# Performance work log

Measured on AMD Instinct MI355X. Metric: run time of the kernel, lower is better.

## Reference

```python
import math
import jax, jax.numpy as jnp
from jax import lax

D_MODEL = 1024
BATCH = 8
SEQ = 2048
DEPTH = 1
DEC_BATCH = 16
DEC_SEQ = 32
PAST_LEN = 2048

CHUNK = 64
SSM_WIDTH = D_MODEL // 2
SSM_P = 16
SSM_G = SSM_WIDTH // SSM_P
SSM_N = 64
HEAD_DIM = 64
N_Q_HEADS = (D_MODEL - SSM_WIDTH) // HEAD_DIM
N_KV_HEADS = 2
KV_REP = N_Q_HEADS // N_KV_HEADS
ATTN_WIDTH = N_Q_HEADS * HEAD_DIM
KV_WIDTH = N_KV_HEADS * HEAD_DIM
WINDOW = 128
WIN_CHUNKS = WINDOW // CHUNK
MIX_WIDTH = SSM_WIDTH + ATTN_WIDTH
IN_WIDTH = SSM_WIDTH + ATTN_WIDTH + 2 * KV_WIDTH
D_FF = 2816
CONV_W = 3
RMS_EPS = 1e-6
ATTN_SCALE = HEAD_DIM ** -0.5


def _rmsnorm(x, g):
    xf = x.astype(jnp.float32)
    xf = xf * lax.rsqrt(jnp.mean(xf * xf, axis=-1, keepdims=True) + RMS_EPS)
    return (xf * g.astype(jnp.float32)).astype(x.dtype)


def _ssm_combine(e1, e2):
    ar1, ai1, br1, bi1 = e1
    ar2, ai2, br2, bi2 = e2
    ar = ar2 * ar1 - ai2 * ai1
    ai = ar2 * ai1 + ai2 * ar1
    br = ar2 * br1 - ai2 * bi1 + br2
    bi = ar2 * bi1 + ai2 * br1 + bi2
    return (ar, ai, br, bi)


def _s5(u, h0_re, h0_im, a_re, a_im, log_dt, b_re, b_im, c_re, c_im, d):
    f32 = jnp.float32
    bsz, L, _ = u.shape
    ug = u.astype(f32).reshape(bsz, L, SSM_G, SSM_P)
    a_re, a_im = a_re.astype(f32), a_im.astype(f32)
    dt = jnp.exp(log_dt.astype(f32))[:, None]
    mag = jnp.exp(a_re * dt)
    abar_re, abar_im = mag * jnp.cos(a_im * dt), mag * jnp.sin(a_im * dt)
    nr, ni = abar_re - 1.0, abar_im
    den = a_re * a_re + a_im * a_im
    coef_re = (nr * a_re + ni * a_im) / den
    coef_im = (ni * a_re - nr * a_im) / den
    bu_re = jnp.einsum('blgp,gnp->blgn', ug, b_re.astype(f32))
    bu_im = jnp.einsum('blgp,gnp->blgn', ug, b_im.astype(f32))
    x_re = coef_re * bu_re - coef_im * bu_im
    x_im = coef_re * bu_im + coef_im * bu_re
    h0_re, h0_im = h0_re.astype(f32), h0_im.astype(f32)
    x_re = x_re.at[:, 0].add(abar_re * h0_re - abar_im * h0_im)
    x_im = x_im.at[:, 0].add(abar_re * h0_im + abar_im * h0_re)
    ar = jnp.broadcast_to(abar_re[None, None], (1, L, SSM_G, SSM_N))
    ai = jnp.broadcast_to(abar_im[None, None], (1, L, SSM_G, SSM_N))
    _, _, h_re, h_im = lax.associative_scan(_ssm_combine, (ar, ai, x_re, x_im), axis=1)
    y = (jnp.einsum('blgn,gpn->blgp', h_re, c_re.astype(f32))
         - jnp.einsum('blgn,gpn->blgp', h_im, c_im.astype(f32))
         + d.astype(f32) * ug)
    return y.reshape(bsz, L, SSM_WIDTH), h_re[:, -1], h_im[:, -1]


def _attend(qb, kb, vb, key_valid, sinks):
    s = jnp.einsum('bnqgrd,bnkgd->bngrqk', qb, kb).astype(jnp.float32) * ATTN_SCALE
    s = jnp.where(key_valid[None, :, None, None, None, :], s, -jnp.inf)
    sink = sinks.astype(jnp.float32).reshape(N_KV_HEADS, KV_REP)[None, None, :, :, None, None]
    m = jnp.maximum(jnp.max(s, axis=-1, keepdims=True), sink)
    p = jnp.exp(s - m)
    p = p / (jnp.sum(p, axis=-1, keepdims=True) + jnp.exp(sink - m))
    return jnp.einsum('bngrqk,bnkgd->bnqgrd', p.astype(vb.dtype), vb)


def _band(t, n_chunks):
    bsz = t.shape[0]
    tp = jnp.pad(t, ((0, 0), (WINDOW, 0), (0, 0), (0, 0)))
    tb = tp.reshape(bsz, n_chunks + WIN_CHUNKS, CHUNK, N_KV_HEADS, HEAD_DIM)
    return jnp.concatenate([tb[:, j:j + n_chunks] for j in range(WIN_CHUNKS + 1)], axis=2)


def _swa_prompt(q, k, v, sinks):
    bsz, L = q.shape[:2]
    n_chunks = L // CHUNK
    qb = q.reshape(bsz, n_chunks, CHUNK, N_KV_HEADS, KV_REP, HEAD_DIM)
    kb, vb = _band(k, n_chunks), _band(v, n_chunks)
    key_chunk = (jnp.arange(n_chunks)[:, None] - WIN_CHUNKS
                 + (jnp.arange((WIN_CHUNKS + 1) * CHUNK) // CHUNK)[None, :])
    o = _attend(qb, kb, vb, key_chunk >= 0, sinks)
    return o.reshape(bsz, L, ATTN_WIDTH)


def _swa_sample(q, k, v, cache_k, cache_v, sinks):
    bsz, L = q.shape[:2]
    kk = jnp.concatenate([cache_k.astype(k.dtype), k], axis=1)[:, None]
    vv = jnp.concatenate([cache_v.astype(v.dtype), v], axis=1)[:, None]
    qb = q[:, None]
    o = _attend(qb, kk, vv, jnp.ones((1, kk.shape[2]), bool), sinks)
    return o.reshape(bsz, L, ATTN_WIDTH)


def _conv_ffn(xn, conv_prev, w_act, w_up, conv_w, conv_b, w_down):
    L = xn.shape[1]
    a = xn @ w_act
    ap = jnp.concatenate([conv_prev.astype(a.dtype), a], axis=1)
    c = conv_b
    for j in range(CONV_W):
        c = c + conv_w[j] * ap[:, j:j + L]
    h = jax.nn.silu(c) * (xn @ w_up)
    return h @ w_down, ap[:, -(CONV_W - 1):]


def _layer(x, h0_re, h0_im, conv_prev, kv_cache, p):
    bsz, L, _ = x.shape
    xn = _rmsnorm(x, p['g_norm1'])
    z = xn @ p['w_in']
    u, q, k, v = jnp.split(z, [SSM_WIDTH, SSM_WIDTH + ATTN_WIDTH,
                               SSM_WIDTH + ATTN_WIDTH + KV_WIDTH], axis=-1)
    y_ssm, h_re, h_im = _s5(u, h0_re, h0_im, p['ssm_a_re'], p['ssm_a_im'], p['ssm_log_dt'],
                            p['ssm_b_re'], p['ssm_b_im'], p['ssm_c_re'], p['ssm_c_im'], p['ssm_d'])
    y_ssm = jax.nn.gelu(y_ssm.astype(x.dtype))
    y_ssm = y_ssm * jax.nn.sigmoid(y_ssm @ p['w_glu'] + p['b_glu'])
    q = q.reshape(bsz, L, N_KV_HEADS, KV_REP, HEAD_DIM)
    k = k.reshape(bsz, L, N_KV_HEADS, HEAD_DIM)
    v = v.reshape(bsz, L, N_KV_HEADS, HEAD_DIM)
    if kv_cache is None:
        y_attn = _swa_prompt(q, k, v, p['attn_sinks'])
        k_rows, v_rows = k[:, -WINDOW:], v[:, -WINDOW:]
    else:
        y_attn = _swa_sample(q, k, v, kv_cache[0], kv_cache[1], p['attn_sinks'])
        k_rows, v_rows = k, v
    mix = jnp.concatenate([_rmsnorm(y_ssm, p['g_ssm_out']),
                           _rmsnorm(y_attn, p['g_attn_out'])], axis=-1) @ p['w_o']
    x = x + mix
    f, conv_state = _conv_ffn(_rmsnorm(x, p['g_norm2']), conv_prev, p['w_ffn_act'], p['w_ffn_up'],
                              p['ffn_conv_w'], p['ffn_conv_b'], p['w_ffn_down'])
    x = x + f
    return x, (h_re, h_im, k_rows, v_rows, conv_state)


def setup_inputs(seed: int = 0) -> dict:
    key = jax.random.key(seed)
    ks = iter(jax.random.split(key, 40))
    f32 = jnp.float32

    def nrm(shape, scale):
        return scale * jax.random.normal(next(ks), shape, f32)

    w_cache = min(WINDOW, PAST_LEN)
    n_idx = jnp.arange(SSM_N, dtype=f32)
    return {
        'x_prompt': nrm((BATCH, SEQ, D_MODEL), 1.0),
        'x_sample': nrm((DEC_BATCH, DEC_SEQ, D_MODEL), 1.0),
        'state_ssm_re': nrm((DEPTH, DEC_BATCH, SSM_G, SSM_N), 0.5),
        'state_ssm_im': nrm((DEPTH, DEC_BATCH, SSM_G, SSM_N), 0.5),
        'cache_attn_k': nrm((DEPTH, DEC_BATCH, w_cache, N_KV_HEADS, HEAD_DIM), 1.0),
        'cache_attn_v': nrm((DEPTH, DEC_BATCH, w_cache, N_KV_HEADS, HEAD_DIM), 1.0),
        'state_ffn_conv': nrm((DEPTH, DEC_BATCH, CONV_W - 1, D_FF), 1.0),
        'g_norm1': 1.0 + nrm((DEPTH, D_MODEL), 0.01),
        'w_in': nrm((DEPTH, D_MODEL, IN_WIDTH), D_MODEL ** -0.5),
        'ssm_a_re': -0.5 + nrm((DEPTH, SSM_G, SSM_N), 0.01),
        'ssm_a_im': math.pi * n_idx + nrm((DEPTH, SSM_G, SSM_N), 0.01),
        'ssm_log_dt': jax.random.uniform(next(ks), (DEPTH, SSM_G), f32,
                                         math.log(1e-3), math.log(1e-1)),
        'ssm_b_re': nrm((DEPTH, SSM_G, SSM_N, SSM_P), (2 * SSM_P) ** -0.5),
        'ssm_b_im': nrm((DEPTH, SSM_G, SSM_N, SSM_P), (2 * SSM_P) ** -0.5),
        'ssm_c_re': nrm((DEPTH, SSM_G, SSM_P, SSM_N), (2 * SSM_N) ** -0.5),
        'ssm_c_im': nrm((DEPTH, SSM_G, SSM_P, SSM_N), (2 * SSM_N) ** -0.5),
        'ssm_d': nrm((DEPTH, SSM_G, SSM_P), 1.0),
        'w_glu': nrm((DEPTH, SSM_WIDTH, SSM_WIDTH), SSM_WIDTH ** -0.5),
        'b_glu': nrm((DEPTH, SSM_WIDTH), 0.01),
        'attn_sinks': nrm((DEPTH, N_Q_HEADS), 0.5),
        'g_ssm_out': 1.0 + nrm((DEPTH, SSM_WIDTH), 0.01),
        'g_attn_out': 1.0 + nrm((DEPTH, ATTN_WIDTH), 0.01),
        'w_o': nrm((DEPTH, MIX_WIDTH, D_MODEL), MIX_WIDTH ** -0.5),
        'g_norm2': 1.0 + nrm((DEPTH, D_MODEL), 0.01),
        'w_ffn_act': nrm((DEPTH, D_MODEL, D_FF), D_MODEL ** -0.5),
        'w_ffn_up': nrm((DEPTH, D_MODEL, D_FF), D_MODEL ** -0.5),
        'ffn_conv_w': nrm((DEPTH, CONV_W, D_FF), CONV_W ** -0.5),
        'ffn_conv_b': nrm((DEPTH, D_FF), 0.01),
        'w_ffn_down': nrm((DEPTH, D_FF, D_MODEL), D_FF ** -0.5),
        'g_final': 1.0 + nrm((D_MODEL,), 0.01),
    }


def reference(x_prompt, x_sample, state_ssm_re, state_ssm_im, cache_attn_k, cache_attn_v,
              state_ffn_conv, g_norm1, w_in, ssm_a_re, ssm_a_im, ssm_log_dt, ssm_b_re, ssm_b_im,
              ssm_c_re, ssm_c_im, ssm_d, w_glu, b_glu, attn_sinks, g_ssm_out, g_attn_out, w_o,
              g_norm2, w_ffn_act, w_ffn_up, ffn_conv_w, ffn_conv_b, w_ffn_down, g_final):
    bp = x_prompt.shape[0]
    h_zero = jnp.zeros((bp, SSM_G, SSM_N), jnp.float32)
    conv_zero = jnp.zeros((bp, CONV_W - 1, D_FF), x_prompt.dtype)
    yp, ys = x_prompt, x_sample
    p_states, s_states = [], []
    for l in range(DEPTH):
        lp = {
            'g_norm1': g_norm1[l], 'w_in': w_in[l], 'ssm_a_re': ssm_a_re[l], 'ssm_a_im': ssm_a_im[l],
            'ssm_log_dt': ssm_log_dt[l], 'ssm_b_re': ssm_b_re[l], 'ssm_b_im': ssm_b_im[l],
# ... rest of the reference not shown
```

## Files before the change

kernel.hip:

```cpp
#include <hip/hip_runtime.h>
#include <hip/hip_cooperative_groups.h>
#include <cstdio>
#include <cstdint>
namespace cg = cooperative_groups;

namespace pg8 {
#define PG8_LAS __attribute__((address_space(3)))
typedef unsigned short bf16_t;
typedef short bf16x8 __attribute__((ext_vector_type(8)));
typedef float f32x4 __attribute__((ext_vector_type(4)));
typedef unsigned u32x4 __attribute__((ext_vector_type(4)));
constexpr int BM = 256, BK = 64, HALF = 128, HTB = HALF * BK * 2  , STAGE_BYTES = 8 * HTB, NXCD = 8, WGM = 8;

__host__ __device__ __forceinline__ int lds_byte(int r, int c) { const int st = (r >> 4) * 2 + (c >> 5), rr = r & 15, cc = c & 31, ob = rr * 64 + cc * 2; return st * 1024 + (ob ^ (((ob >> 9) & 1) << 5)); }
__host__ __device__ __forceinline__ void stage_rc(int b, int& R, int& C) { const int st = b / 1024, sb = b % 1024, swz = sb ^ (((sb >> 9) & 1) << 5); R = (st >> 1) * 16 + swz / 64; C = (st & 1) * 32 + (swz % 64) / 2; }
__host__ __device__ __forceinline__ int perm32(int rho) { const int n = rho >> 4, i = rho & 15; return 8 * (i >> 2) + 4 * n + (i & 3); }

struct Unit { int pm, pn; };
struct Gemm { const bf16_t* A; const bf16_t* Bt; int M, N, K; };

struct StaticOrder {
    int nM, nN, nwg, G, c;
    __host__ __device__ void init(int M, int N, int G_, int c_) { nM = M / BM; nN = N / BM; nwg = nM * nN; G = G_; c = c_; }
    __host__ __device__ bool next(int i, Unit& u) const {
// ... 568 lines not shown
        const bf16_t* up = WSP(bf16_t, WS_U) + (size_t)(row0 + (lane >> 3)) * 512 + wave * 64 + (lane & 7) * 8;
#pragma unroll
        for (int i = 0; i < 4; ++i) *(LAS u32x4*)(ust + (32 + (lane >> 3) + 8 * i) * LDU + (lane & 7) * 8) = *(const u32x4*)(up + (size_t)i * 8 * 512);
    }
#pragma unroll 1
    for (int gi = 0; gi < 4; ++gi) {
        const int g = wave * 4 + gi;
        f32x4 acc0 = (f32x4){0.f, 0.f, 0.f, 0.f}, acc1 = acc0;
        const bf16_t* Kg = WSP(bf16_t, WS_KT) + (size_t)g * 8192 + lane * 8;
        const LAS bf16_t* ub = ust + (32 + fr - (fq >> 1)) * LDU + gi * 16 + (fq & 1) * 8;
#pragma unroll
        for (int kk = 0; kk < 16; ++kk) {
            const bf16x8 kf = *(const bf16x8*)(Kg + kk * 512);
            acc1 = MFMA16(kf, *(const LAS bf16x8*)(ub + (16 - 2 * kk) * LDU), acc1);
            if (kk < 8) acc0 = MFMA16(kf, *(const LAS bf16x8*)(ub - 2 * kk * LDU), acc0);
        }
        const float* hre; const float* him;
        if (ci < 512) { hre = WSP(float, WS_HIN) + ((size_t)ci * 32 + g) * 128; him = hre + 64; }
        else { hre = F.in[2] + ((size_t)(ci - 512) * 32 + g) * 64; him = F.in[3] + ((size_t)(ci - 512) * 32 + g) * 64; }
#pragma unroll
        for (int nh = 0; nh < 2; ++nh) {
            const int n0 = nh * 32 + fq * 8;
            const f32x4 hr0 = *(const f32x4*)(hre + n0), hr1 = *(const f32x4*)(hre + n0 + 4), hi0 = *(const f32x4*)(him + n0), hi1 = *(const f32x4*)(him + n0 + 4);
            const bf16_t* cp = WSP(bf16_t, WS_CT) + (size_t)g * 2048 + lane * 8;
            const bf16x8 cref = *(const bf16x8*)(cp + nh * 512), cimf = *(const bf16x8*)(cp + (2 + nh) * 512);
#pragma unroll
            for (int mt = 0; mt < 2; ++mt) {
                const float* pp = WSP(float, WS_PRE) + (size_t)g * 4096 + (mt * 2 + nh) * 1024 + lane * 4;
                const f32x4 pr0 = *(const f32x4*)pp, pr1 = *(const f32x4*)(pp + 256), pi0 = *(const f32x4*)(pp + 512), pi1 = *(const f32x4*)(pp + 768);
                const f32x4 gr0 = pr0 * hr0 - pi0 * hi0, gr1 = pr1 * hr1 - pi1 * hi1, gi0 = pr0 * hi0 + pi0 * hr0, gi1 = pr1 * hi1 + pi1 * hr1;
                const bf16x8 gre = __builtin_bit_cast(bf16x8, pack8(gr0, gr1)), gim = __builtin_bit_cast(bf16x8, pack8(gi0, gi1));
                if (mt == 0) { acc0 = MFMA16(cref, gre, acc0); acc0 = MFMA16(cimf, gim, acc0); }
                else         { acc1 = MFMA16(cref, gre, acc1); acc1 = MFMA16(cimf, gim, acc1); }
            }
        }
        {   u32x2 w; w.x = pk2(gelu_tanh(acc0[0]), gelu_tanh(acc0[1])); w.y = pk2(gelu_tanh(acc0[2]), gelu_tanh(acc0[3]));
            *(LAS u32x2*)(y1 + fr * LDY + g * 16 + fq * 4) = w;
            w.x = pk2(gelu_tanh(acc1[0]), gelu_tanh(acc1[1])); w.y = pk2(gelu_tanh(acc1[2]), gelu_tanh(acc1[3]));
            *(LAS u32x2*)(y1 + (16 + fr) * LDY + g * 16 + fq * 4) = w; }
    }
    __syncthreads();
    f32x4 a2[2][4];
#pragma unroll
    for (int mt = 0; mt < 2; ++mt)
#pragma unroll
        for (int nt = 0; nt < 4; ++nt) a2[mt][nt] = (f32x4){0.f, 0.f, 0.f, 0.f};
    const bf16_t* Wg = WSP(bf16_t, WS_WGLU) + (size_t)(wave * 4) * 8192 + lane * 8;
#pragma unroll 4
    for (int kk = 0; kk < 16; ++kk) {
        bf16x8 yf[2], wf[4];
#pragma unroll
        for (int mt = 0; mt < 2; ++mt) yf[mt] = *(const LAS bf16x8*)(y1 + (mt * 16 + fr) * LDY + kk * 32 + fq * 8);
#pragma unroll
        for (int nt = 0; nt < 4; ++nt) wf[nt] = *(const bf16x8*)(Wg + (size_t)nt * 8192 + kk * 512);
#pragma unroll
        for (int mt = 0; mt < 2; ++mt)
#pragma unroll
            for (int nt = 0; nt < 4; ++nt) a2[mt][nt] = MFMA16(wf[nt], yf[mt], a2[mt][nt]);
    }
    float q2[2] = {0.f, 0.f};
#pragma unroll
    for (int mt = 0; mt < 2; ++mt)
#pragma unroll
        for (int nt = 0; nt < 4; ++nt) {
            const int n = wave * 64 + nt * 16 + fq * 4;
            const f32x4 bias = *(const f32x4*)(F.in[18] + n);
            const u32x2 yw = *(const LAS u32x2*)(y1 + (mt * 16 + fr) * LDY + n);
            const float y0 = bflo(yw.x), y1v = bfhi(yw.x), y2v = bflo(yw.y), y3 = bfhi(yw.y);
            f32x4 r; r[0] = y0 * sigm(a2[mt][nt][0] + bias[0]); r[1] = y1v * sigm(a2[mt][nt][1] + bias[1]); r[2] = y2v * sigm(a2[mt][nt][2] + bias[2]); r[3] = y3 * sigm(a2[mt][nt][3] + bias[3]);
            a2[mt][nt] = r; q2[mt] += r[0] * r[0] + r[1] * r[1] + r[2] * r[2] + r[3] * r[3];
        }
    q2[0] = xsum4(q2[0]); q2[1] = xsum4(q2[1]);
    if (fq == 0) { ssq[wave * 32 + fr] = q2[0]; ssq[wave * 32 + 16 + fr] = q2[1]; }
    __syncthreads();
#pragma unroll
    for (int mt = 0; mt < 2; ++mt) {
        float tot = 0.f;
#pragma unroll
        for (int w = 0; w < 8; ++w) tot += ssq[w * 32 + mt * 16 + fr];
        const float rs = rsqrtf(tot * (1.0f / 512.0f) + EPS);
#pragma unroll
        for (int nt = 0; nt < 4; ++nt) {
            const int n = wave * 64 + nt * 16 + fq * 4;
            const f32x4 g = *(const f32x4*)(F.in[20] + n);
            u32x2 w; w.x = pk2(a2[mt][nt][0] * rs * g[0], a2[mt][nt][1] * rs * g[1]); w.y = pk2(a2[mt][nt][2] * rs * g[2], a2[mt][nt][3] * rs * g[3]);
            *(u32x2*)(WSP(bf16_t, WS_MIX) + (size_t)(row0 + mt * 16 + fr) * D + n) = w;
        }
    }
    __syncthreads();
}

DI void late_weights(const Frame& F) {
    constexpr int T_WO = 256, T_WA = 16 * 44, T_WD = 44 * 16;
    LAS float* scr = (LAS float*)F.lds;
    const int nskip = ((36 + 272 + 528) % F.G), G = F.G - nskip;
    if (F.bid < nskip || G <= 0) return;
    int r = F.bid - nskip;
#define P0_LOOP(COUNT) for (int i = r; i < (COUNT); i += G)
#define P0_NEXT(COUNT) r = (r + G - (COUNT) % G) % G
    P0_LOOP(T_WO) p0_transpose(F.in[22], D, nullptr, WSP(bf16_t, WS_WO), D, (i % 16) * 64, (i / 16) * 64, (i / 16) * 64, scr, F.tid);
    P0_NEXT(T_WO);
    P0_LOOP(T_WA) { const int n0 = (i / 16) * 64; p0_transpose(F.in[24], FF, F.in[23], WSP(bf16_t, WS_W1), D, (i % 16) * 64, n0, (n0 >> 7) * 256 + (n0 & 127), scr, F.tid); }
    P0_NEXT(T_WA);
    P0_LOOP(T_WA) { const int n0 = (i / 16) * 64; p0_transpose(F.in[25], FF, F.in[23], WSP(bf16_t, WS_W1), D, (i % 16) * 64, n0, (n0 >> 7) * 256 + 128 + (n0 & 127), scr, F.tid); }
    P0_NEXT(T_WA);
    P0_LOOP(T_WD) p0_transpose(F.in[28], D, nullptr, WSP(bf16_t, WS_W2), FF, (i % 44) * 64, (i / 44) * 64, (i / 44) * 64, scr, F.tid);
    P0_NEXT(T_WD);
#undef P0_LOOP
#undef P0_NEXT
}

DI void p3_loop(const Frame& F) {
    constexpr int T_PRE = 36 + 272, T_P3 = 528;
    unsigned* hc = WSP(unsigned, WS_CTL) + 3584 + 224;
    p3_zero(F);
    const int r0 = T_PRE % F.G, c0 = (F.bid >= r0) ? F.bid - r0 : F.bid + F.G - r0;
    for (int ci = c0; ci < T_P3; ci += F.G) {
        if (ci < 512) {
            if (F.tid == 0) {
                while (__hip_atomic_load((GAS unsigned*)(hc + (ci >> 6)), __ATOMIC_RELAXED, __HIP_MEMORY_SCOPE_AGENT) < 4u) __builtin_amdgcn_s_sleep(1);
                __builtin_amdgcn_fence(__ATOMIC_ACQUIRE, "agent");
                asm volatile("s_waitcnt vmcnt(0)" ::: "memory");
            }
            __syncthreads();
        }
        p3_task(F, ci);
    }
}

DI void panel_rs(float* part, unsigned* cnt, LAS float* lx, int pm, int pn, float* rs_out = nullptr) {
    const int tid = threadIdx.x;
    __syncthreads();
    if (tid < 256) st_agent(part + (size_t)(pm * 4 + pn) * 256 + tid, lx[tid] + lx[256 + tid] + lx[512 + tid] + lx[768 + tid]);
    asm volatile("s_waitcnt vmcnt(0)" ::: "memory");
    __syncthreads();
    if (tid == 0) arrive_and_wait(cnt + pm, 4u);
    __syncthreads();
    if (tid < 256) { const float* pp = part + (size_t)pm * 1024 + tid; const float r = rsqrtf((ld_agent(pp) + ld_agent(pp + 256) + ld_agent(pp + 512) + ld_agent(pp + 768)) * (1.0f / D) + EPS); lx[1024 + tid] = r;
        if (rs_out && pn == 0) rs_out[pm * 256 + tid] = r; }
    __syncthreads();
}
struct EpiOut {
    static constexpr bool PERM = true, AFTER_DRAIN = false;
    const float* xp; float* RS; bf16_t* X1B; float* part; unsigned* cnt; LAS float* lx;
    DI void operator()(const f32x4 (&acc_)[2][2][4][2], const pg8::Unit& u, int wr, int wc, int fr, int fq) const {
        f32x4 (&acc)[2][2][4][2] = const_cast<f32x4 (&)[2][2][4][2]>(acc_);
        const int row0 = u.pm * 256 + wr * 64 + fr, col0 = u.pn * 256 + wc * 32 + 8 * fq;
#pragma unroll
        for (int ai = 0; ai < 2; ++ai)
#pragma unroll
            for (int m = 0; m < 4; ++m) {
                const size_t ro = (size_t)(row0 + ai * 128 + m * 16) * D + col0;
                float q = 0.f;
#pragma unroll
                for (int bj = 0; bj < 2; ++bj) {
                    const f32x4 v0 = acc[ai][bj][m][0] + *(const f32x4*)(xp + ro + bj * 128), v1 = acc[ai][bj][m][1] + *(const f32x4*)(xp + ro + bj * 128 + 4);
                    acc[ai][bj][m][0] = v0; acc[ai][bj][m][1] = v1;
                    q += v0[0] * v0[0] + v0[1] * v0[1] + v0[2] * v0[2] + v0[3] * v0[3] + v1[0] * v1[0] + v1[1] * v1[1] + v1[2] * v1[2] + v1[3] * v1[3];
                }
                q = xsum4(q);
                if (fq == 0) lx[wc * 256 + ai * 128 + wr * 64 + m * 16 + fr] = q;
            }
        panel_rs(part, cnt, lx, u.pm, u.pn, RS);
#pragma unroll
        for (int ai = 0; ai < 2; ++ai)
#pragma unroll
            for (int m = 0; m < 4; ++m) {
                const float rs = lx[1024 + ai * 128 + wr * 64 + m * 16 + fr];
                const size_t ro = (size_t)(row0 + ai * 128 + m * 16) * D + col0;
#pragma unroll
                for (int bj = 0; bj < 2; ++bj) *(u32x4*)(X1B + ro + bj * 128) = pack8(acc[ai][bj][m][0] * rs, acc[ai][bj][m][1] * rs);
            }
    }
};

struct EpiFfn {
    static constexpr bool PERM = true, AFTER_DRAIN = false;
    unsigned char* ws; const float* const* in; float* out; LAS float* bnd;
    DI void operator()(const f32x4 (&acc)[2][2][4][2], const pg8::Unit& u, int wr, int wc, int fr, int fq) const {
        const bf16_t* const X1B = (const bf16_t*)(ws + WS_X1B); const bf16_t* const W1T = (const bf16_t*)(ws + WS_W1);
        bf16_t* const H = (bf16_t*)(ws + WS_H); const float* const cstate = in[6];
        const int pm = u.pm, pn = u.pn, rowt = pm * 256, wave = wr * 4 + wc, tid = threadIdx.x;
        const bool sample = pm >= 64;
        const int cl = wc * 32 + 8 * fq, ff = pn * 128 + cl;
        LAS float* cwl = bnd + 17 * 2 * 128;
        if (tid < 128) { const float* cw = in[26] + pn * 128 + tid; cwl[tid] = cw[0]; cwl[128 + tid] = cw[FF]; cwl[256 + tid] = cw[2 * FF]; cwl[384 + tid] = in[27][pn * 128 + tid]; }
#pragma unroll
        for (int ai = 0; ai < 2; ++ai)
#pragma unroll
            for (int m = 0; m < 4; ++m) {
                const int blk = 8 * ai + 4 * wr + m;
                if (fr >= 14) {
                    const f32x4 a0 = acc[ai][0][m][0], a1 = acc[ai][0][m][1];
                    if (!sample || (blk & 1) == 0) { LAS float* bp = bnd + ((blk + 1) * 2 + (fr - 14)) * 128 + cl; *(LAS f32x4*)bp = a0; *(LAS f32x4*)(bp + 4) = a1; }
                    if (sample && (blk & 1)) { float* sp = out + O_SCONV + ((size_t)((pm - 64) * 8 + (blk >> 1)) * 2 + (fr - 14)) * FF + ff; *(f32x4*)sp = a0; *(f32x4*)(sp + 4) = a1; }
                    if (!sample && (pm & 7) == 7 && blk == 15) { float* sp = out + O_PCONV + ((size_t)(pm >> 3) * 2 + (fr - 14)) * FF + ff; *(f32x4*)sp = a0; *(f32x4*)(sp + 4) = a1; }
                    if (sample && (blk & 1) == 0) {
                        const float* sp = cstate + ((size_t)((pm - 64) * 8 + (blk >> 1)) * 2 + (fr - 14)) * FF + ff;
                        LAS float* bp = bnd + (blk * 2 + (fr - 14)) * 128 + cl; *(LAS f32x4*)bp = *(const f32x4*)sp; *(LAS f32x4*)(bp + 4) = *(const f32x4*)(sp + 4);
                    }
                    if (!sample && (pm & 7) == 0 && blk == 0) { LAS float* bp = bnd + (fr - 14) * 128 + cl; *(LAS f32x4*)bp = (f32x4){0.f, 0.f, 0.f, 0.f}; *(LAS f32x4*)(bp + 4) = (f32x4){0.f, 0.f, 0.f, 0.f}; }
                }
            }
        if (!sample && (pm & 7) != 0) {
            const int lane = fq * 16 + fr;
            const bf16_t* xp = X1B + (size_t)(rowt - 2) * D + lane * 8;
            const u32x4 xa0 = *(const u32x4*)xp, xa1 = *(const u32x4*)(xp + 512), xb0 = *(const u32x4*)(xp + D), xb1 = *(const u32x4*)(xp + D + 512);
#pragma unroll 1
            for (int ps = 0; ps < 4; ++ps) {
                float p0[4], p1[4];
                const bf16_t* wp = W1T + (size_t)(pn * 256 + wave * 16 + ps * 4) * D + lane * 8;
#pragma unroll
                for (int c = 0; c < 4; ++c) {
                    const u32x4 a = *(const u32x4*)(wp + (size_t)c * D), b = *(const u32x4*)(wp + (size_t)c * D + 512);
                    float s0 = 0.f, s1 = 0.f;
#pragma unroll
                    for (int j = 0; j < 4; ++j) {
                        s0 = dot2bf(a[j], xa0[j], s0); s0 = dot2bf(b[j], xa1[j], s0);
                        s1 = dot2bf(a[j], xb0[j], s1); s1 = dot2bf(b[j], xb1[j], s1);
                    }
                    p0[c] = s0; p1[c] = s1;
                }
#define HALO_STEP(N, BIT) _Pragma("unroll") for (int c = 0; c < N; ++c) { const bool hi_ = (lane & BIT) != 0; \
                    const float s0_ = hi_ ? p0[c] : p0[c + N], s1_ = hi_ ? p1[c] : p1[c + N]; \
                    const float r0_ = __shfl_xor(s0_, BIT), r1_ = __shfl_xor(s1_, BIT); \
                    p0[c] = (hi_ ? p0[c + N] : p0[c]) + r0_; p1[c] = (hi_ ? p1[c + N] : p1[c]) + r1_; }
                HALO_STEP(2, 32) HALO_STEP(1, 16)
#undef HALO_STEP
                float t0 = p0[0], t1 = p1[0];
                t0 += __shfl_xor(t0, 8); t1 += __shfl_xor(t1, 8); t0 += __shfl_xor(t0, 4); t1 += __shfl_xor(t1, 4); t0 += __shfl_xor(t0, 2); t1 += __shfl_xor(t1, 2); t0 += __shfl_xor(t0, 1); t1 += __shfl_xor(t1, 1);
                if ((lane & 15) == 0) { const int col = wave * 16 + ps * 4 + ((lane >> 5) & 1) * 2 + ((lane >> 4) & 1);
                    bnd[col] = t0; bnd[128 + col] = t1; }
            }
        }
        __syncthreads();
#pragma unroll
        for (int ai = 0; ai < 2; ++ai)
#pragma unroll
            for (int m = 0; m < 4; ++m) {
                const int blk = 8 * ai + 4 * wr + m, row = rowt + ai * 128 + wr * 64 + m * 16 + fr;
                f32x4 hv[2];
#pragma unroll
                for (int n = 0; n < 2; ++n) {
                    const f32x4 cur = acc[ai][0][m][n], upv = acc[ai][1][m][n];
                    f32x4 p1, p2;
#pragma unroll
                    for (int e = 0; e < 4; ++e) { p1[e] = dpp_shr<0x111>(cur[e]); p2[e] = dpp_shr<0x112>(cur[e]); }
                    const f32x4 b0 = *(const LAS f32x4*)(bnd + (blk * 2 + 0) * 128 + cl + 4 * n), b1 = *(const LAS f32x4*)(bnd + (blk * 2 + 1) * 128 + cl + 4 * n);
                    if (fr == 0) { p1 = b1; p2 = b0; } else if (fr == 1) { p2 = b1; }
                    const LAS float* wl = cwl + cl + 4 * n;
                    const f32x4 c = *(const LAS f32x4*)(wl + 384) + *(const LAS f32x4*)wl * p2 + *(const LAS f32x4*)(wl + 128) * p1 + *(const LAS f32x4*)(wl + 256) * cur;
#pragma unroll
                    for (int e = 0; e < 4; ++e) hv[n][e] = c[e] * sigm(c[e]) * upv[e];
                }
                *(u32x4*)(H + (size_t)row * FF + ff) = pack8(hv[0], hv[1]);
            }
        __syncthreads();
    }
};

struct EpiDown {
    static constexpr bool PERM = true, AFTER_DRAIN = false;
    float* out; const bf16_t* X1B; const float* RS; const float* gfin; float* part; unsigned* cnt; LAS float* lx;
    DI void operator()(const f32x4 (&acc_)[2][2][4][2], const pg8::Unit& u, int wr, int wc, int fr, int fq) const {
        f32x4 (&acc)[2][2][4][2] = const_cast<f32x4 (&)[2][2][4][2]>(acc_);
        const int row0 = u.pm * 256 + wr * 64 + fr, col0 = u.pn * 256 + wc * 32 + 8 * fq;
#pragma unroll
        for (int ai = 0; ai < 2; ++ai)
#pragma unroll
            for (int m = 0; m < 4; ++m) {
                const int row = row0 + ai * 128 + m * 16;
                const bf16_t* xrow = X1B + (size_t)row * D + col0;
                const float ir = 1.0f / RS[row];
                float q = 0.f;
#pragma unroll
                for (int bj = 0; bj < 2; ++bj) {
                    const u32x4 xw = *(const u32x4*)(xrow + bj * 128);
                    const f32x4 x0 = (f32x4){bflo(xw.x), bfhi(xw.x), bflo(xw.y), bfhi(xw.y)}, x1v = (f32x4){bflo(xw.z), bfhi(xw.z), bflo(xw.w), bfhi(xw.w)};
                    const f32x4 v0 = acc[ai][bj][m][0] + x0 * ir, v1 = acc[ai][bj][m][1] + x1v * ir;
                    acc[ai][bj][m][0] = v0; acc[ai][bj][m][1] = v1;
                    q += v0[0] * v0[0] + v0[1] * v0[1] + v0[2] * v0[2] + v0[3] * v0[3] + v1[0] * v1[0] + v1[1] * v1[1] + v1[2] * v1[2] + v1[3] * v1[3];
                }
                q = xsum4(q);
                if (fq == 0) lx[wc * 256 + ai * 128 + wr * 64 + m * 16 + fr] = q;
            }
        panel_rs(part, cnt, lx, u.pm, u.pn);
        f32x4 gv[2][2];
#pragma unroll
        for (int bj = 0; bj < 2; ++bj) { gv[bj][0] = *(const f32x4*)(gfin + col0 + bj * 128); gv[bj][1] = *(const f32x4*)(gfin + col0 + bj * 128 + 4); }
#pragma unroll
        for (int ai = 0; ai < 2; ++ai)
#pragma unroll
            for (int m = 0; m < 4; ++m) {
                float* orow = out + (size_t)(row0 + ai * 128 + m * 16) * D + col0;
                const float rs = lx[1024 + ai * 128 + wr * 64 + m * 16 + fr];
#pragma unroll
                for (int bj = 0; bj < 2; ++bj) { *(f32x4*)(orow + bj * 128) = acc[ai][bj][m][0] * rs * gv[bj][0]; *(f32x4*)(orow + bj * 128 + 4) = acc[ai][bj][m][1] * rs * gv[bj][1]; }
            }
    }
};


template <int K> DI f32x4 mini_tile_ks(const Frame& F, const bf16_t* __restrict__ A, const bf16_t* __restrict__ Bt, int row0, int col0) {
    constexpr int KS = K / 8, LDR = 68;
    const int lane = F.lane, fr = lane & 15, fq = lane >> 4;
    const bf16_t* ap = A + (size_t)(row0 + fr) * K + F.wave * KS + fq * 8;
    const bf16_t* bp = Bt + (size_t)(col0 + fr) * K + F.wave * KS + fq * 8;
    f32x4 acc[2][4];
#pragma unroll
    for (int mt = 0; mt < 2; ++mt)
#pragma unroll
        for (int nt = 0; nt < 4; ++nt) acc[mt][nt] = (f32x4){0.f, 0.f, 0.f, 0.f};
#pragma unroll 2
    for (int kk = 0; kk < KS / 32; ++kk) {
        bf16x8 xa[2], wb[4];
#pragma unroll
        for (int mt = 0; mt < 2; ++mt) xa[mt] = *(const bf16x8*)(ap + (size_t)mt * 16 * K + kk * 32);
#pragma unroll
        for (int nt = 0; nt < 4; ++nt) wb[nt] = *(const bf16x8*)(bp + (size_t)nt * 16 * K + kk * 32);
#pragma unroll
        for (int mt = 0; mt < 2; ++mt)
#pragma unroll
            for (int nt = 0; nt < 4; ++nt) acc[mt][nt] = MFMA16(wb[nt], xa[mt], acc[mt][nt]);
    }
    LAS float* red = (LAS float*)F.lds;
#pragma unroll
    for (int mt = 0; mt < 2; ++mt)
#pragma unroll
        for (int nt = 0; nt < 4; ++nt) *(LAS f32x4*)(red + F.wave * (32 * LDR) + (mt * 16 + fr) * LDR + nt * 16 + fq * 4) = acc[mt][nt];
    __syncthreads();
    f32x4 sum = (f32x4){0.f, 0.f, 0.f, 0.f};
#pragma unroll
    for (int w = 0; w < 8; ++w) sum += *(const LAS f32x4*)(red + w * (32 * LDR) + (F.tid >> 4) * LDR + (F.tid & 15) * 4);
    __syncthreads();
    return sum;
}
constexpr int MINI_PARK = LDS_X + 8192;
DI void p4_sample_a(const Frame& F) {
    if (F.bid >= 256) return;
    float* PS = WSP(float, WS_PARTS); unsigned* cnt = WSP(unsigned, WS_CTL) + 3584 + 192;
    const int t = F.bid, rg = t & 15, cg = t >> 4, rl = F.tid >> 4, row = MP + rg * 32 + rl, n0 = cg * 64 + (F.tid & 15) * 4;
    const f32x4 acc = mini_tile_ks<D>(F, WSP(bf16_t, WS_MIX), WSP(bf16_t, WS_WO), MP + rg * 32, cg * 64);
    const f32x4 v = acc + *(const f32x4*)(F.in[1] + (size_t)(row - MP) * D + n0);
    float q = v[0] * v[0] + v[1] * v[1] + v[2] * v[2] + v[3] * v[3];
    q += __shfl_xor(q, 1); q += __shfl_xor(q, 2); q += __shfl_xor(q, 4); q += __shfl_xor(q, 8);
    if ((F.tid & 15) == 0) st_agent(PS + (size_t)(rg * 16 + cg) * 32 + rl, q);
    *(LAS f32x4*)(F.lds + MINI_PARK + F.tid * 16) = v;
    asm volatile("s_waitcnt vmcnt(0)" ::: "memory");
    __syncthreads();
    if (F.tid == 0) (void)__hip_atomic_fetch_add((GAS unsigned*)(cnt + rg), 1u, __ATOMIC_RELAXED, __HIP_MEMORY_SCOPE_AGENT);
}
DI void p4_sample_b(const Frame& F) {
    if (F.bid >= 256) return;
    float* PS = WSP(float, WS_PARTS); unsigned* cnt = WSP(unsigned, WS_CTL) + 3584 + 192;
    const int t = F.bid, rg = t & 15, cg = t >> 4, rl = F.tid >> 4, row = MP + rg * 32 + rl, n0 = cg * 64 + (F.tid & 15) * 4;
    if (F.tid == 0) wait_ge16(cnt + rg);
    __syncthreads();
    float tot = 0.f;
#pragma unroll
    for (int c = 0; c < 16; ++c) tot += ld_agent(PS + (size_t)(rg * 16 + c) * 32 + rl);
    const float rs = rsqrtf(tot * (1.0f / D) + EPS);
    const f32x4 v = *(const LAS f32x4*)(F.lds + MINI_PARK + F.tid * 16);
    *(f32x4*)(WSP(float, WS_X1F) + (size_t)row * D + n0) = v;
    u32x2 w; w.x = pk2(v[0] * rs, v[1] * rs); w.y = pk2(v[2] * rs, v[3] * rs); *(u32x2*)(WSP(bf16_t, WS_X1B) + (size_t)row * D + n0) = w;
}
DI void p6_sample_a(const Frame& F) {
    if (F.bid >= 256) return;
    float* PS = WSP(float, WS_PARTS); unsigned* cnt = WSP(unsigned, WS_CTL) + 3584 + 208;
    const int t = F.bid, rg = t & 15, cg = t >> 4, rl = F.tid >> 4, row = MP + rg * 32 + rl, n0 = cg * 64 + (F.tid & 15) * 4;
    const f32x4 acc = mini_tile_ks<FF>(F, WSP(bf16_t, WS_H), WSP(bf16_t, WS_W2), MP + rg * 32, cg * 64);
    const f32x4 v = acc + *(const f32x4*)(WSP(float, WS_X1F) + (size_t)row * D + n0);
    float q = v[0] * v[0] + v[1] * v[1] + v[2] * v[2] + v[3] * v[3];
    q += __shfl_xor(q, 1); q += __shfl_xor(q, 2); q += __shfl_xor(q, 4); q += __shfl_xor(q, 8);
    if ((F.tid & 15) == 0) st_agent(PS + (size_t)(rg * 16 + cg) * 32 + rl, q);
    *(LAS f32x4*)(F.lds + MINI_PARK + F.tid * 16) = v;
    asm volatile("s_waitcnt vmcnt(0)" ::: "memory");
    __syncthreads();
    if (F.tid == 0) (void)__hip_atomic_fetch_add((GAS unsigned*)(cnt + rg), 1u, __ATOMIC_RELAXED, __HIP_MEMORY_SCOPE_AGENT);
}
DI void p6_sample_b(const Frame& F) {
    if (F.bid >= 256) return;
    float* PS = WSP(float, WS_PARTS); unsigned* cnt = WSP(unsigned, WS_CTL) + 3584 + 208;
    const int t = F.bid, rg = t & 15, cg = t >> 4, rl = F.tid >> 4, row = MP + rg * 32 + rl, n0 = cg * 64 + (F.tid & 15) * 4;
    if (F.tid == 0) wait_ge16(cnt + rg);
    __syncthreads();
    float tot = 0.f;
#pragma unroll
    for (int c = 0; c < 16; ++c) tot += ld_agent(PS + (size_t)(rg * 16 + c) * 32 + rl);
    const float rs = rsqrtf(tot * (1.0f / D) + EPS);
    const f32x4 v = *(const LAS f32x4*)(F.lds + MINI_PARK + F.tid * 16);
    *(f32x4*)(F.out + (size_t)row * D + n0) = v * rs * *(const f32x4*)(F.in[29] + n0);
}

#define RLX_AGENT __ATOMIC_RELAXED, __HIP_MEMORY_SCOPE_AGENT
#define XB_TMO      128
#define XB_XCNT(j)  (256  + 64 * (j))
#define XB_XSUB(j)  (1280 + 64 * (j))
#define XB_XGEN(j)  (2304 + 64 * (j))
#define XB_TOP      3328
#define XB_TOPGEN   3392
#define XCD_BAR_WORDS 3456
#define XB_SPIN_CAP (1u << 18)

__device__ __forceinline__ unsigned xb_ld(unsigned* p)              { return __hip_atomic_load(p, __ATOMIC_RELAXED, __HIP_MEMORY_SCOPE_AGENT); }
__device__ __forceinline__ unsigned xb_add(unsigned* p, unsigned v) { return __hip_atomic_fetch_add(p, v, __ATOMIC_RELAXED, __HIP_MEMORY_SCOPE_AGENT); }
__device__ __forceinline__ unsigned xb_xcc_id() { return (unsigned)__builtin_amdgcn_s_getreg((3 << 11) | 20) & 0xFu; }
#define XB_SPIN(cond, bar) do { unsigned _sp = 0; while (cond) { __builtin_amdgcn_s_sleep(1); \
    if ((++_sp & 255u) == 0u) { if (xb_ld(&(bar)[XB_TMO])) break; if (_sp > XB_SPIN_CAP) { atomicAdd(&(bar)[XB_TMO], 1u); break; } } } } while (0)

struct XcdBarrier {
    unsigned* bar; unsigned x;
    volatile LAS unsigned* st;
};

__device__ __forceinline__ XcdBarrier xcd_barrier_post(unsigned* bar, volatile LAS unsigned* st) {
    XcdBarrier b; b.bar = bar; b.x = xb_xcc_id(); b.st = st;
    if (threadIdx.x == 0) (void)xb_add(&bar[XB_XCNT(b.x)], 1u);
    return b;
}
__device__ __forceinline__ void xcd_barrier_complete(unsigned* bar, unsigned x, unsigned& nloc, unsigned& nx) {
    const unsigned G = gridDim.x * gridDim.y * gridDim.z;
    unsigned sum, cnt, mine, sp = 0u;
    for (;;) {
        sum = 0u; cnt = 0u; mine = 0u;
#pragma unroll
        for (unsigned j = 0; j < 16; ++j) { const unsigned c = xb_ld(&bar[XB_XCNT(j)]); sum += c; cnt += (c > 0u) ? 1u : 0u; mine = (j == x) ? c : mine; }
        if (sum == G) break;
        __builtin_amdgcn_s_sleep(1);
        if ((++sp & 255u) == 0u) { if (xb_ld(&bar[XB_TMO])) break; if (sp > XB_SPIN_CAP) { atomicAdd(&bar[XB_TMO], 1u); break; } }
    }
    nloc = mine > 0u ? mine : 1u; nx = cnt > 0u ? cnt : 1u;
}

__device__ __forceinline__ void xcd_barrier(const XcdBarrier& b) {
    asm volatile("s_waitcnt vmcnt(0)" ::: "memory");
    __syncthreads();
    if (threadIdx.x == 0) {
        unsigned* bar = b.bar;
        __builtin_amdgcn_s_waitcnt(0);
        unsigned nloc = b.st[0], nx = b.st[1];
        if (nloc == 0u) { xcd_barrier_complete(bar, b.x, nloc, nx); b.st[0] = nloc; b.st[1] = nx; }
        const unsigned old = xb_add(&bar[XB_XSUB(b.x)], 1u);
        const unsigned gen = old / nloc;
        if (old + 1u == (gen + 1u) * nloc) {
            __builtin_amdgcn_fence(__ATOMIC_RELEASE, "agent");
            asm volatile("s_waitcnt vmcnt(0)" ::: "memory");
            const unsigned og = xb_add(&bar[XB_TOP], 1u);
            const unsigned tg = og / nx;
            if (og + 1u == (tg + 1u) * nx) xb_add(&bar[XB_TOPGEN], 1u);
            else XB_SPIN(xb_ld(&bar[XB_TOPGEN]) == tg, bar);
            __builtin_amdgcn_fence(__ATOMIC_ACQUIRE, "agent");
            xb_add(&bar[XB_XGEN(b.x)], 1u);
            asm volatile("s_waitcnt vmcnt(0)" ::: "memory");
        } else {
            XB_SPIN(xb_ld(&bar[XB_XGEN(b.x)]) == gen, bar);
            __builtin_amdgcn_fence(__ATOMIC_ACQUIRE, "agent");
            asm volatile("s_waitcnt vmcnt(0)" ::: "memory");
        }
    }
    __syncthreads();
}

DI void grid_bar(unsigned* ctr, unsigned target) {
    asm volatile("s_waitcnt vmcnt(0)" ::: "memory");
    __syncthreads();
    if (threadIdx.x == 0) {
        __builtin_amdgcn_fence(__ATOMIC_RELEASE, "agent");
        asm volatile("s_waitcnt vmcnt(0)" ::: "memory");
        (void)__hip_atomic_fetch_add(ctr, 1u, __ATOMIC_RELAXED, __HIP_MEMORY_SCOPE_AGENT);
        while (__hip_atomic_load(ctr, __ATOMIC_RELAXED, __HIP_MEMORY_SCOPE_AGENT) < target) __builtin_amdgcn_s_sleep(1);
        __builtin_amdgcn_fence(__ATOMIC_ACQUIRE, "agent");
        asm volatile("s_waitcnt vmcnt(0)" ::: "memory");
    }
    __syncthreads();
}

#ifndef PH_MASK
#define PH_MASK 255
#endif
__global__ void __launch_bounds__(512, 2) mega_fwd(Args args) {
    extern __shared__ __attribute__((aligned(16))) unsigned char lds_raw[];
    cg::grid_group grid = cg::this_grid();
    Frame F;
    F.lds = (LAS unsigned char*)lds_raw; F.tid = threadIdx.x; F.lane = F.tid & 63; F.wave = __builtin_amdgcn_readfirstlane(F.tid >> 6);
    F.G = gridDim.x; F.bid = blockIdx.x; F.in = args.in; F.out = args.out; F.ws = args.ws;
    const int lo = args.ph_lo, hi = args.ph_hi;
#define IN(k) (((PH_MASK >> (k)) & 1) && lo <= (k) && (k) < hi)
    volatile LAS unsigned* xb_st = (volatile LAS unsigned*)(F.lds + LDS_BYTES - 64);
    if (F.tid < 2) xb_st[F.tid] = 0u;
    __syncthreads();
    XcdBarrier xbar; xbar.bar = WSP(unsigned, WS_CTL); xbar.x = 0; xbar.st = xb_st;
    if (lo + 1 < hi) xbar = xcd_barrier_post(WSP(unsigned, WS_CTL), xb_st);
    unsigned bar_n = 0;
#ifdef USE_CG_SYNC
#define SEAM(k) do { if (lo <= (k) && (k) + 1 < hi) grid.sync(); } while (0)
#else
#ifdef USE_CENTRAL_BAR
#define SEAM(k) do { if (lo <= (k) && (k) + 1 < hi) { bar_n += (unsigned)F.G; grid_bar(WSP(unsigned, WS_CTL) + 3520, bar_n); } } while (0)
#else
#define SEAM(k) do { if (lo <= (k) && (k) + 1 < hi) xcd_barrier(xbar); } while (0)
#endif
#endif
    if (hi > 8) grid.sync();
#ifndef REP_MASK
#define REP_MASK 0
#endif
#define REPS(k) for (int rep_ = 0; rep_ < 1 + ((REP_MASK >> (k)) & 1); ++rep_)
    if (IN(0)) { p0_prologue(F); } SEAM(0);
#ifdef EXTRA_SYNC
    for (int i_ = 0; i_ < EXTRA_SYNC; ++i_) SEAM(0);
#endif
#if (REP_MASK >> 0) & 1
    p0_prologue(F); grid.sync();
#endif
    if (IN(1)) {
        pg8::Gemm g{WSP(bf16_t, WS_XN), WSP(bf16_t, WS_WIN), M, INW, D}; pg8::StaticOrder S; S.init(M, INW, F.G, F.bid);
        EpiIn E{F.ws, F.out};
        pg8::gemm_phase<EpiIn, pg8::StaticOrder, true, true>(F.lds, g, S, E);
        p1_tail(F);
    } SEAM(1);
    if (IN(2)) { p23_phase(F); p3_loop(F); late_weights(F); }
#if (REP_MASK >> 2) & 1
    p2_phase(F); grid.sync();
#endif
    SEAM(2);
#if (REP_MASK >> 3) & 1
    for (int t = F.bid; t < 528; t += F.G) p3_task(F, t); grid.sync();
#endif
    if (IN(4)) {
        p4_sample_a(F);
        pg8::Gemm g{WSP(bf16_t, WS_MIX), WSP(bf16_t, WS_WO), MP, D, D}; pg8::StaticOrder S; S.init(MP, D, F.G, F.bid);
        EpiOut E{F.in[0], WSP(float, WS_SSQ), WSP(bf16_t, WS_X1B), WSP(float, WS_PART), WSP(unsigned, WS_CTL) + 3584 + 128, (LAS float*)(F.lds + LDS_X)};
        pg8::gemm_phase<EpiOut, pg8::StaticOrder, true, true>(F.lds, g, S, E);
        p4_sample_b(F);
    } SEAM(4);
    if (IN(5)) {
        pg8::Gemm g{WSP(bf16_t, WS_X1B), WSP(bf16_t, WS_W1), M, 2 * FF, D}; pg8::StaticOrder S; S.init(M, 2 * FF, F.G, F.bid);
        EpiFfn E{F.ws, F.in, F.out, (LAS float*)(F.lds + LDS_X)};
        pg8::gemm_phase<EpiFfn, pg8::StaticOrder, true, true>(F.lds, g, S, E);
    } SEAM(5);
    if (IN(6)) {
        p6_sample_a(F);
        pg8::Gemm g{WSP(bf16_t, WS_H), WSP(bf16_t, WS_W2), MP, D, FF}; pg8::StaticOrder S; S.init(MP, D, F.G, F.bid);
        EpiDown E{F.out, WSP(bf16_t, WS_X1B), WSP(float, WS_SSQ), F.in[29], WSP(float, WS_PART), WSP(unsigned, WS_CTL) + 3584 + 64, (LAS float*)(F.lds + LDS_X)};
        pg8::gemm_phase<EpiDown, pg8::StaticOrder, true, true>(F.lds, g, S, E);
        p6_sample_b(F);
    }
#undef IN
#undef SEAM
}

extern "C" void kernel_launch(void* const* d_in, const int* in_sizes, int n_in, void* d_out, int out_size, void* d_ws, size_t ws_size, hipStream_t stream) {
    static int grid = 0;
    if (grid == 0) {
        if (n_in != 30 || ws_size < WS_END) { fprintf(stderr, "kernel_launch: unexpected n_in %d / ws_size %zu (need %zu)\n", n_in, ws_size, (size_t)WS_END); grid = -1; return; }
        int dev = 0, cus = 0, per_cu = 0;
        (void)hipGetDevice(&dev); (void)hipDeviceGetAttribute(&cus, hipDeviceAttributeMultiprocessorCount, dev);
        if (hipFuncSetAttribute((const void*)mega_fwd, hipFuncAttributeMaxDynamicSharedMemorySize, LDS_BYTES) != hipSuccess) { fprintf(stderr, "hipFuncSetAttribute failed\n"); grid = -1; return; }
        if (hipOccupancyMaxActiveBlocksPerMultiprocessor(&per_cu, (const void*)mega_fwd, 512, LDS_BYTES) != hipSuccess || per_cu < 1) { fprintf(stderr, "occupancy query: %d\n", per_cu); per_cu = 1; }
        (void)hipGetLastError();
        grid = cus * (per_cu > 1 ? 1 : per_cu);
        if (grid <= 0) grid = 256;
    }
    if (grid < 0) return;
    Args a{};
    for (int i = 0; i < 30; ++i) a.in[i] = (const float*)d_in[i];
    a.out = (float*)d_out; a.ws = (unsigned char*)d_ws;
    (void)hipMemsetAsync((unsigned char*)d_ws + WS_CTL, 0, 16384, stream);
#if N_LAUNCHES == 1
    a.ph_lo = 0; a.ph_hi = 8;
    void* kargs[] = {&a};
    hipError_t e = hipLaunchCooperativeKernel((const void*)mega_fwd, dim3(grid), dim3(512), kargs, LDS_BYTES, stream);
    if (e != hipSuccess) fprintf(stderr, "cooperative launch failed: %s (grid %d)\n", hipGetErrorString(e), grid);
#else
    for (int p = 0; p < 8; ++p) { a.ph_lo = p; a.ph_hi = p + 1; for (int r = 0; r < 1 + ((HOST_REP >> p) & 1); ++r) hipLaunchKernelGGL(mega_fwd, dim3(grid), dim3(512), LDS_BYTES, stream, a); }
#endif
}
```

Before: 618.6 us.

## Stage mini-tile GEMM operands through LDS with output-tile wave split

The small 32x64 tile GEMM for the decode path previously split K across 8 waves, each loading its operands straight from global memory, then reduced 8 partial tiles through LDS. It now loads A and B chunks of 256 K-columns cooperatively into padded LDS with register prefetch of the next chunk. Each wave owns one 16x16 output sub-tile over the full K, so the 8-way cross-wave reduction disappears. The cost is two barriers per K chunk and serialized MFMA chains per wave, with K/32 dependent MFMAs per wave instead of spread across waves.

```diff
diff --git a/kernel.hip b/kernel.hip
--- a/kernel.hip
+++ b/kernel.hip
@@ -894,38 +894,38 @@
 
 
 template <int K> DI f32x4 mini_tile_ks(const Frame& F, const bf16_t* __restrict__ A, const bf16_t* __restrict__ Bt, int row0, int col0) {
-    constexpr int KS = K / 8, LDR = 68;
-    const int lane = F.lane, fr = lane & 15, fq = lane >> 4;
-    const bf16_t* ap = A + (size_t)(row0 + fr) * K + F.wave * KS + fq * 8;
-    const bf16_t* bp = Bt + (size_t)(col0 + fr) * K + F.wave * KS + fq * 8;
-    f32x4 acc[2][4];
-#pragma unroll
-    for (int mt = 0; mt < 2; ++mt)
-#pragma unroll
-        for (int nt = 0; nt < 4; ++nt) acc[mt][nt] = (f32x4){0.f, 0.f, 0.f, 0.f};
-#pragma unroll 2
-    for (int kk = 0; kk < KS / 32; ++kk) {
-        bf16x8 xa[2], wb[4];
-#pragma unroll
-        for (int mt = 0; mt < 2; ++mt) xa[mt] = *(const bf16x8*)(ap + (size_t)mt * 16 * K + kk * 32);
-#pragma unroll
-        for (int nt = 0; nt < 4; ++nt) wb[nt] = *(const bf16x8*)(bp + (size_t)nt * 16 * K + kk * 32);
-#pragma unroll
-        for (int mt = 0; mt < 2; ++mt)
-#pragma unroll
-            for (int nt = 0; nt < 4; ++nt) acc[mt][nt] = MFMA16(wb[nt], xa[mt], acc[mt][nt]);
+    constexpr int KC = 256, LDT = 264, NCH = K / KC, LDR = 68;
+    const int tid = F.tid, lane = F.lane, fr = lane & 15, fq = lane >> 4, mt = F.wave & 1, nt = F.wave >> 1;
+    LAS bf16_t* tile = (LAS bf16_t*)F.lds;
+    const bf16_t* src[6]; int dst[6];
+#pragma unroll
+    for (int j = 0; j < 6; ++j) { const int p = tid + 512 * j, r = p >> 5, c = (p & 31) * 8;
+        src[j] = (r < 32 ? A + (size_t)(row0 + r) * K : Bt + (size_t)(col0 + r - 32) * K) + c; dst[j] = r * LDT + c; }
+    u32x4 pre[6];
+#pragma unroll
+    for (int j = 0; j < 6; ++j) pre[j] = *(const u32x4*)src[j];
+    f32x4 acc = (f32x4){0.f, 0.f, 0.f, 0.f};
+#pragma unroll 1
+    for (int ch = 0; ch < NCH; ++ch) {
+#pragma unroll
+        for (int j = 0; j < 6; ++j) *(LAS u32x4*)(tile + dst[j]) = pre[j];
+        __syncthreads();
+        if (ch + 1 < NCH) {
+#pragma unroll
+            for (int j = 0; j < 6; ++j) pre[j] = *(const u32x4*)(src[j] + (size_t)(ch + 1) * KC);
+        }
+        const LAS bf16_t* xa = tile + (mt * 16 + fr) * LDT + fq * 8;
+        const LAS bf16_t* wb = tile + (32 + nt * 16 + fr) * LDT + fq * 8;
+#pragma unroll
+        for (int ks = 0; ks < KC / 32; ++ks) acc = MFMA16(*(const LAS bf16x8*)(wb + ks * 32), *(const LAS bf16x8*)(xa + ks * 32), acc);
+        __syncthreads();
     }
     LAS float* red = (LAS float*)F.lds;
-#pragma unroll
-    for (int mt = 0; mt < 2; ++mt)
-#pragma unroll
-        for (int nt = 0; nt < 4; ++nt) *(LAS f32x4*)(red + F.wave * (32 * LDR) + (mt * 16 + fr) * LDR + nt * 16 + fq * 4) = acc[mt][nt];
-    __syncthreads();
-    f32x4 sum = (f32x4){0.f, 0.f, 0.f, 0.f};
-#pragma unroll
-    for (int w = 0; w < 8; ++w) sum += *(const LAS f32x4*)(red + w * (32 * LDR) + (F.tid >> 4) * LDR + (F.tid & 15) * 4);
-    __syncthreads();
-    return sum;
+    *(LAS f32x4*)(red + (mt * 16 + fr) * LDR + nt * 16 + fq * 4) = acc;
+    __syncthreads();
+    const f32x4 out = *(const LAS f32x4*)(red + (tid >> 4) * LDR + (tid & 15) * 4);
+    __syncthreads();
+    return out;
 }
 constexpr int MINI_PARK = LDS_X + 8192;
 DI void p4_sample_a(const Frame& F) {
```

Result: no change. 618.0 us (-0.1%).
